# Kernel tuning notes

Hardware: AMD Instinct MI355X
Metric: run time of the kernel (lower is better)

The kernel has to match this reference:

```python
"""One layer of a bidirectional hybrid encoder trunk with parallel head groups.

Layer (pre-RMSNorm, plain residual adds):
  x = x + 1/2 * SwiGLU_1(RMSNorm(x))                      # macaron half-step FFN
  h = RMSNorm(x); z = h @ W_in                             # one combined input projection
  z -> [q | k | v | g] (retention head group) and [p] (pooling channel groups)
  retention: rotary q/k, bidirectional multi-scale decay, chunkwise recurrent form,
             per-head RMS norm, swish(g) output gate
  pooling  : 4 channel groups, centred mean over 2/4/8/16 positions minus self,
             per-group linear map, per-channel scale
  x = x + concat(retention, pooling) @ W_out               # one output projection
  x = x + 1/2 * SwiGLU_2(RMSNorm(x))                      # macaron half-step FFN
Final RMSNorm.

Inputs: x (BATCH, SEQ, D_MODEL) float32, positions (BATCH, SEQ) int32, per-layer
weights stacked over DEPTH. Output: (BATCH, SEQ, D_MODEL).
"""
import jax, jax.numpy as jnp
from jax import lax

D_MODEL = 4096
BATCH = 1
SEQ = 16384
DEPTH = 1

MIX_DIM = D_MODEL
RET_DIM = MIX_DIM // 2
POOL_DIM = MIX_DIM - RET_DIM
RET_HEADS = 8
RET_HEAD_DIM = RET_DIM // RET_HEADS
POOL_WINDOWS = (2, 4, 8, 16)
POOL_GROUPS = len(POOL_WINDOWS)
POOL_GROUP_DIM = POOL_DIM // POOL_GROUPS
PROJ_DIM = 4 * RET_DIM + POOL_DIM
D_FF = ((8 * D_MODEL // 3 + 255) // 256) * 256
CHUNK = 128
ROPE_BASE = 10000.0
EPS = 1e-6


def _rmsnorm(x, gain):
    xf = x.astype(jnp.float32)
    y = xf * lax.rsqrt(jnp.mean(xf * xf, axis=-1, keepdims=True) + EPS)
    return (y * gain.astype(jnp.float32)).astype(x.dtype)


def _swiglu(h, w_gate, w_up, w_down):
    return (jax.nn.silu(h @ w_gate) * (h @ w_up)) @ w_down


def _rotary(t, positions):
    d = t.shape[-1]
    freqs = 1.0 / (ROPE_BASE ** (jnp.arange(0, d, 2, dtype=jnp.float32) / d))
    ang = positions.astype(jnp.float32)[..., None] * freqs
    cos = jnp.cos(ang)[:, :, None, :]
    sin = jnp.sin(ang)[:, :, None, :]
    tf = t.astype(jnp.float32)
    t1, t2 = tf[..., : d // 2], tf[..., d // 2:]
    return jnp.concatenate([t1 * cos - t2 * sin, t1 * sin + t2 * cos], axis=-1)


def _retention_one_direction(q, k, v, log_gamma, include_diag):
    '''Chunkwise retention sum_{m<=n} gamma^(n-m) (q_n . k_m) v_m.
    q, k, v: (B, H, S, D) float32; log_gamma: (H,) float32 (negative).
    include_diag=False drops the m == n term.'''
    b, h, s, d = q.shape
    n_chunks = s // CHUNK

    def to_chunks(t):
        return t.reshape(b, h, n_chunks, CHUNK, t.shape[-1]).transpose(2, 0, 1, 3, 4)

    idx = jnp.arange(CHUNK, dtype=jnp.float32)
    rel = idx[:, None] - idx[None, :]
    mask = (rel >= 0) if include_diag else (rel > 0)
    lg = log_gamma[:, None, None]
    intra_decay = jnp.where(mask[None], jnp.exp(jnp.where(mask[None], rel[None], 0.0) * lg), 0.0)
    q_decay = jnp.exp((idx + 1.0)[None, :] * log_gamma[:, None])[..., None]
    k_decay = jnp.exp((CHUNK - 1.0 - idx)[None, :] * log_gamma[:, None])[..., None]
    chunk_decay = jnp.exp(CHUNK * log_gamma)[:, None, None]

    def step(state, qkv):
        qc, kc, vc = qkv
        scores = jnp.einsum('bhid,bhjd->bhij', qc, kc) * intra_decay
        inner = jnp.einsum('bhij,bhje->bhie', scores, vc)
        cross = jnp.einsum('bhid,bhde->bhie', qc * q_decay, state)
        state = state * chunk_decay + jnp.einsum('bhjd,bhje->bhde', kc * k_decay, vc)
        return state, inner + cross

    state0 = jnp.zeros((b, h, d, v.shape[-1]), jnp.float32)
    _, out = lax.scan(step, state0, (to_chunks(q), to_chunks(k), to_chunks(v)))
    return out.transpose(1, 2, 0, 3, 4).reshape(b, h, s, v.shape[-1])


def _bidirectional_retention(q, k, v, logit_fwd, logit_bwd):
    lg_f = jax.nn.log_sigmoid(logit_fwd.astype(jnp.float32))
    lg_b = jax.nn.log_sigmoid(logit_bwd.astype(jnp.float32))
    out_f = _retention_one_direction(q, k, v, lg_f, True)
    flip = lambda t: t[:, :, ::-1]
    out_b = flip(_retention_one_direction(flip(q), flip(k), flip(v), lg_b, False))
    return out_f + out_b


def _centred_mean_minus_self(p, window):
    b, s, c = p.shape
    cs = jnp.concatenate([jnp.zeros((b, 1, c), p.dtype), jnp.cumsum(p, axis=1)], axis=1)
    lo = window // 2
    hi = window - 1 - lo
    n = jnp.arange(s)
    start = jnp.clip(n - lo, 0, s)
    end = jnp.clip(n + hi + 1, 0, s)
    total = cs[:, end] - cs[:, start]
    count = (end - start).astype(p.dtype)
    return total / count[None, :, None] - p


def setup_inputs(seed: int = 0) -> dict:
    key = jax.random.key(seed)
    ks = jax.random.split(key, 24)
    f32 = jnp.float32

    def nrm(k, shape, fan_in):
        return jax.random.normal(k, shape, f32) * (fan_in ** -0.5)

    def gain(k, shape):
        return 1.0 + 0.02 * jax.random.normal(k, shape, f32)

    hh = jnp.arange(RET_HEADS, dtype=f32)
    gamma = 1.0 - jnp.exp2(-5.0 - hh)
    base_logit = jnp.log(gamma) - jnp.log1p(-gamma)

    x = jax.random.normal(ks[0], (BATCH, SEQ, D_MODEL), f32)
    positions = jnp.broadcast_to(jnp.arange(SEQ, dtype=jnp.int32)[None, :], (BATCH, SEQ))
    return {
        'x': x,
        'positions': positions,
        'ffn1_norm': gain(ks[1], (DEPTH, D_MODEL)),
        'ffn1_w_gate': nrm(ks[2], (DEPTH, D_MODEL, D_FF), D_MODEL),
        'ffn1_w_up': nrm(ks[3], (DEPTH, D_MODEL, D_FF), D_MODEL),
        'ffn1_w_down': nrm(ks[4], (DEPTH, D_FF, D_MODEL), D_FF),
        'mix_norm': gain(ks[5], (DEPTH, D_MODEL)),
        'w_in': nrm(ks[6], (DEPTH, D_MODEL, PROJ_DIM), D_MODEL),
        'ret_decay_fwd': base_logit[None] + 0.1 * jax.random.normal(ks[7], (DEPTH, RET_HEADS), f32),
        'ret_decay_bwd': base_logit[None] + 0.1 * jax.random.normal(ks[8], (DEPTH, RET_HEADS), f32),
        'ret_head_norm': gain(ks[9], (DEPTH, RET_DIM)),
        'pool_w': nrm(ks[10], (DEPTH, POOL_GROUPS, POOL_GROUP_DIM, POOL_GROUP_DIM), POOL_GROUP_DIM),
        'pool_scale': gain(ks[11], (DEPTH, POOL_DIM)),
        'w_out': nrm(ks[12], (DEPTH, MIX_DIM, D_MODEL), MIX_DIM),
        'ffn2_norm': gain(ks[13], (DEPTH, D_MODEL)),
        'ffn2_w_gate': nrm(ks[14], (DEPTH, D_MODEL, D_FF), D_MODEL),
        'ffn2_w_up': nrm(ks[15], (DEPTH, D_MODEL, D_FF), D_MODEL),
        'ffn2_w_down': nrm(ks[16], (DEPTH, D_FF, D_MODEL), D_FF),
        'final_norm': gain(ks[17], (D_MODEL,)),
    }


def reference(x, positions, ffn1_norm, ffn1_w_gate, ffn1_w_up, ffn1_w_down, mix_norm, w_in,
              ret_decay_fwd, ret_decay_bwd, ret_head_norm, pool_w, pool_scale, w_out,
              ffn2_norm, ffn2_w_gate, ffn2_w_up, ffn2_w_down, final_norm):
    b, s, _ = x.shape
    for layer in range(DEPTH):
        x = x + 0.5 * _swiglu(_rmsnorm(x, ffn1_norm[layer]), ffn1_w_gate[layer],
                              ffn1_w_up[layer], ffn1_w_down[layer])

        h = _rmsnorm(x, mix_norm[layer])
        z = h @ w_in[layer]
        q, k, v, g, p = jnp.split(z, [RET_DIM, 2 * RET_DIM, 3 * RET_DIM, 4 * RET_DIM], axis=-1)

        q = _rotary(q.reshape(b, s, RET_HEADS, RET_HEAD_DIM), positions)
        k = _rotary(k.reshape(b, s, RET_HEADS, RET_HEAD_DIM), positions) * (RET_HEAD_DIM ** -0.5)
        v = v.reshape(b, s, RET_HEADS, RET_HEAD_DIM).astype(jnp.float32)
        ret = _bidirectional_retention(q.transpose(0, 2, 1, 3), k.transpose(0, 2, 1, 3),
                                       v.transpose(0, 2, 1, 3),
                                       ret_decay_fwd[layer], ret_decay_bwd[layer])
        ret = ret.transpose(0, 2, 1, 3)
        ret = ret * lax.rsqrt(jnp.mean(ret * ret, axis=-1, keepdims=True) + EPS)
        ret = ret.reshape(b, s, RET_DIM) * ret_head_norm[layer].astype(jnp.float32)
        ret = (ret * jax.nn.silu(g.astype(jnp.float32))).astype(x.dtype)

        pf = p.astype(jnp.float32).reshape(b, s, POOL_GROUPS, POOL_GROUP_DIM)
        pooled = jnp.stack([_centred_mean_minus_self(pf[:, :, gi], w)
                            for gi, w in enumerate(POOL_WINDOWS)], axis=2)
        pool_out = jnp.einsum('bsgc,gcd->bsgd', pooled, pool_w[layer].astype(jnp.float32))
        pool_out = (pool_out.reshape(b, s, POOL_DIM) * pool_scale[layer].astype(jnp.float32)).astype(x.dtype)

        x = x + jnp.concatenate([ret, pool_out], axis=-1) @ w_out[layer]

        x = x + 0.5 * _swiglu(_rmsnorm(x, ffn2_norm[layer]), ffn2_w_gate[layer],
                              ffn2_w_up[layer], ffn2_w_down[layer])
    return _rmsnorm(x, final_norm)
```

## Files before the change

kernel.hip:

```cpp
#include <hip/hip_runtime.h>
#include <cstdio>
#include <cstdint>

namespace pg8 {
#define PG8_LAS __attribute__((address_space(3)))
typedef unsigned short bf16_t;
typedef short bf16x8 __attribute__((ext_vector_type(8)));
typedef float f32x4 __attribute__((ext_vector_type(4)));
typedef unsigned u32x4 __attribute__((ext_vector_type(4)));
constexpr int BM = 256, BK = 64, HALF = 128, HTB = HALF * BK * 2  , STAGE_BYTES = 8 * HTB, NXCD = 8, WGM = 8;

__host__ __device__ __forceinline__ int lds_byte(int r, int c) { const int st = (r >> 4) * 2 + (c >> 5), rr = r & 15, cc = c & 31, ob = rr * 64 + cc * 2; return st * 1024 + (ob ^ (((ob >> 9) & 1) << 5)); }
__host__ __device__ __forceinline__ void stage_rc(int b, int& R, int& C) { const int st = b / 1024, sb = b % 1024, swz = sb ^ (((sb >> 9) & 1) << 5); R = (st >> 1) * 16 + swz / 64; C = (st & 1) * 32 + (swz % 64) / 2; }
__host__ __device__ __forceinline__ int perm32(int rho) { const int n = rho >> 4, i = rho & 15; return 8 * (i >> 2) + 4 * n + (i & 3); }

struct Unit { int pm, pn, z; };
struct Gemm { const bf16_t* A; const bf16_t* Bt; int lda, ldb, K; };

struct SchedGrid {
    int nM, nN, nwg, G, c; size_t astep, bstep;
    __device__ __forceinline__ void init(int nM_, int nN_, int G_, int c_, int lda, int ldb) { nM = nM_; nN = nN_; nwg = nM * nN; G = G_; c = c_; astep = (size_t)BM * lda * 2; bstep = (size_t)BM * ldb * 2; }
    __device__ __forceinline__ bool next(int i, Unit& u) const {
        const long L = (long)i * G + c; if (L >= nwg) return false;
        int wgid = (int)L; { const int q = nwg / NXCD, r = nwg % NXCD, xcd = wgid % NXCD, off = wgid / NXCD; wgid = (xcd < r ? xcd * (q + 1) : r * (q + 1) + (xcd - r) * q) + off; }
// ... 80 lines not shown
        cur = nxt; cA = nA; cB = nB; ++ui;
        if (wr == 1) PG8_BAR;
    }
    PG8_WAIT_V(0);
    PG8_BAR;
#undef PG8_SA
#undef PG8_SB
#undef PG8_STAGE
#undef PG8_LDA
#undef PG8_LDB
#undef PG8_MMA
#undef PG8_WAIT_V
#undef PG8_WAIT_L
#undef PG8_BAR
#undef PG8_SCHED
}
}

constexpr int NWAVES = 8;
constexpr int S_ = 16384, DM = 4096, FF = 11008, PROJ = 10240, RD = 2048, NH = 8, HD = 256, CH = 256, NCH = S_ / CH, PD = 2048;
constexpr float EPS = 1e-6f;
constexpr int KCAT = 768;

constexpr size_t MiB = 1u << 20;
constexpr size_t WS_CTL = 0, CTL_ZERO_BYTES = 1 * MiB;
constexpr size_t WS_TAB = 1 * MiB;
constexpr size_t WS_CS = 2 * MiB;
constexpr size_t WS_WPOOL = 18 * MiB;
constexpr size_t WS_WIN = 20 * MiB, WS_WOUT = 100 * MiB, WS_WGU2 = 132 * MiB, WS_WD2 = 304 * MiB;
constexpr size_t WS_XB = 390 * MiB;
constexpr size_t WS_WGU1 = 518 * MiB, WS_WD1 = 690 * MiB, WS_ACT = 776 * MiB;
constexpr size_t WS_QROW = 518 * MiB, WS_KROW = 582 * MiB, WS_KDT = 646 * MiB  , WS_GS = 774 * MiB, WS_PB = 838 * MiB, WS_POOLED = 902 * MiB;
constexpr size_t WS_ACAT = 966 * MiB, WS_BCAT = 1158 * MiB, WS_END = 1350 * MiB;
constexpr size_t WS_X2B = 518 * MiB;
static_assert(WS_WIN + (size_t)PROJ * DM * 2 <= WS_WOUT && WS_WOUT + (size_t)DM * DM * 2 <= WS_WGU2 && WS_WGU2 + (size_t)2 * FF * DM * 2 <= WS_WD2 && WS_WD2 + (size_t)DM * FF * 2 <= WS_XB, "weights map");
static_assert(WS_XB + (size_t)S_ * DM * 2 <= WS_WGU1 && WS_WGU1 + (size_t)2 * FF * DM * 2 <= WS_WD1 && WS_WD1 + (size_t)DM * FF * 2 <= WS_ACT && WS_ACT + (size_t)S_ * FF * 2 <= WS_END, "ffn map");
static_assert(WS_ACAT + (size_t)NH * S_ * KCAT * 2 <= WS_BCAT && WS_BCAT + (size_t)NH * NCH * HD * KCAT * 2 <= WS_END && WS_POOLED + (size_t)S_ * PD * 2 <= WS_ACAT, "mixer map");
constexpr int CW_BAR = 4096;
constexpr int CW_RSQ = 16384;

constexpr int RING_OFF = 0, RING_BYTES = 131072;
constexpr int LDS_BYTES = 147456;
constexpr int EPI_SCR_OFF = 135168;
constexpr int MISC_OFF = LDS_BYTES - 256;
constexpr int TR_LD = 65, TR_BYTES = 64 * TR_LD * 4;
static_assert(NWAVES * TR_BYTES <= EPI_SCR_OFF + 4096 && EPI_SCR_OFF + 4096 <= MISC_OFF, "LDS map");

#define GAS __attribute__((address_space(1)))
#define LAS __attribute__((address_space(3)))
typedef unsigned short bf16;
typedef unsigned v4u __attribute__((ext_vector_type(4)));
typedef unsigned v2u __attribute__((ext_vector_type(2)));
typedef float f32x4 __attribute__((ext_vector_type(4)));
typedef GAS unsigned gu32;
#define RLX_AGENT __ATOMIC_RELAXED, __HIP_MEMORY_SCOPE_AGENT
#define LDS_WAIT() asm volatile("s_waitcnt lgkmcnt(0)" ::: "memory")
#define VM_WAIT() asm volatile("s_waitcnt vmcnt(0)" ::: "memory")
__device__ __forceinline__ unsigned f2bf(float f) { unsigned u = __builtin_bit_cast(unsigned, f); return (u + 0x7fffu + ((u >> 16) & 1u)) >> 16; }
__device__ __forceinline__ unsigned pk2(float lo, float hi) { return pg8::cvt_pk_bf16(lo, hi); }
__device__ __forceinline__ float bf2f(unsigned h) { return __builtin_bit_cast(float, h << 16); }
__device__ __forceinline__ float fast_exp2(float x) { return __builtin_amdgcn_exp2f(x); }
__device__ __forceinline__ float silu_f(float x) { return x * __builtin_amdgcn_rcpf(1.0f + fast_exp2(-1.4426950408889634f * x)); }
__device__ __forceinline__ float log2_sigmoid(float x) { return -log1pf(expf(-x)) * 1.4426950408889634f; }

#define XB_TMO      128
#define XB_XCNT(j)  (256  + 64 * (j))
#define XB_XSUB(j)  (1280 + 64 * (j))
// ... 53 lines not shown
            asm volatile("s_waitcnt vmcnt(0)" ::: "memory");
        } else {
            XB_SPIN(xb_ld(&bar[XB_XGEN(b.x)]) == gen, bar);
            __builtin_amdgcn_fence(__ATOMIC_ACQUIRE, "agent");
            asm volatile("s_waitcnt vmcnt(0)" ::: "memory");
        }
    }
    __syncthreads();
}

using pg8::Unit;
typedef pg8::f32x4 accv;

__device__ __forceinline__ v4u pack8(const accv& v0, const accv& v1) { v4u w; w.x = pk2(v0[0], v0[1]); w.y = pk2(v0[2], v0[3]); w.z = pk2(v1[0], v1[1]); w.w = pk2(v1[2], v1[3]); return w; }

struct EpiGateUp {
    static constexpr bool PERM = true;
    const float* rowsq; bf16* act;
    __device__ __forceinline__ void operator()(const accv (&acc)[2][2][4][2], const Unit& u, int wr, int wc, int fr, int fq) const {
        const int row0 = u.pm * 256 + wr * 64 + fr, col0 = u.pn * 128 + wc * 32 + 8 * fq;
#pragma unroll
        for (int ai = 0; ai < 2; ++ai)
#pragma unroll
            for (int m = 0; m < 4; ++m) { const int row = row0 + ai * 128 + m * 16; const float rs = 1.0f / sqrtf(rowsq[row] * (1.0f / DM) + EPS);
                accv o[2];
#pragma unroll
                for (int n = 0; n < 2; ++n)
#pragma unroll
                    for (int j = 0; j < 4; ++j) { const float g = acc[ai][0][m][n][j] * rs, up = acc[ai][1][m][n][j] * rs; o[n][j] = silu_f(g) * up; }
                *(v4u*)(act + (size_t)row * FF + col0) = pack8(o[0], o[1]); }
    }
};

struct EpiResid {
    static constexpr bool PERM = true;
    const float* xold; float* xnew; bf16* xb; float* rowsq; float scale;
    __device__ __forceinline__ void operator()(const accv (&acc)[2][2][4][2], const Unit& u, int wr, int wc, int fr, int fq) const {
        const int row0 = u.pm * 256 + wr * 64 + fr, col0 = u.pn * 256 + wc * 32 + 8 * fq;
#pragma unroll
        for (int ai = 0; ai < 2; ++ai)
#pragma unroll
            for (int m = 0; m < 4; ++m) { const int row = row0 + ai * 128 + m * 16; const size_t off = (size_t)row * DM + col0; float ss = 0.f;
#pragma unroll
                for (int bj = 0; bj < 2; ++bj) { accv v[2];
#pragma unroll
                    for (int n = 0; n < 2; ++n) { const accv xo = *(const accv*)(xold + off + bj * 128 + 4 * n); v[n] = xo + acc[ai][bj][m][n] * scale;
                        *(accv*)(xnew + off + bj * 128 + 4 * n) = v[n]; ss += (v[n][0] * v[n][0] + v[n][1] * v[n][1]) + (v[n][2] * v[n][2] + v[n][3] * v[n][3]); }
                    if (xb) *(v4u*)(xb + off + bj * 128) = pack8(v[0], v[1]); }
                ss += __shfl_xor(ss, 16); ss += __shfl_xor(ss, 32);
                if (fq == 0) atomicAdd(rowsq + row, ss);
                asm volatile("" ::: "memory"); }
    }
};

struct EpiZ {
    static constexpr bool PERM = true;
    const float* rowsq; const float* cs; const float* l2tab;
    bf16 *qrow, *krow, *kdt, *gs, *pb, *acat, *bcat;
    __device__ __forceinline__ void operator()(const accv (&acc)[2][2][4][2], const Unit& u, int wr, int wc, int fr, int fq) const {
        const int type = u.pn >> 3, h = u.pn & 7, c = u.pm;
        const int i0 = wr * 64 + fr, d1 = wc * 32 + 8 * fq;
        if (type <= 1) {
            const float l2a = l2tab[h], l2b = l2tab[8 + h];
#pragma unroll
            for (int ai = 0; ai < 2; ++ai)
#pragma unroll
                for (int m = 0; m < 4; ++m) { const int i = i0 + ai * 128 + m * 16, s = c * 256 + i;
                    const float rs = 1.0f / sqrtf(rowsq[s] * (1.0f / DM) + EPS);
                    const accv c0 = *(const accv*)(cs + (size_t)s * 128 + d1), c1 = *(const accv*)(cs + (size_t)s * 128 + d1 + 4);
                    const accv s0 = *(const accv*)(cs + (size_t)S_ * 128 + (size_t)s * 128 + d1), s1 = *(const accv*)(cs + (size_t)S_ * 128 + (size_t)s * 128 + d1 + 4);
                    accv r1[2], r2[2];
                    r1[0] = acc[ai][0][m][0] * c0 - acc[ai][1][m][0] * s0; r1[1] = acc[ai][0][m][1] * c1 - acc[ai][1][m][1] * s1;
                    r2[0] = acc[ai][0][m][0] * s0 + acc[ai][1][m][0] * c0; r2[1] = acc[ai][0][m][1] * s1 + acc[ai][1][m][1] * c1;
                    if (type == 0) {
                        const size_t o = (size_t)s * RD + h * 256 + d1;
                        *(v4u*)(qrow + o) = pack8(r1[0] * rs, r1[1] * rs); *(v4u*)(qrow + o + 128) = pack8(r2[0] * rs, r2[1] * rs);
                        const float sf = rs * fast_exp2(l2a * (float)(i + 1)), sb = rs * fast_exp2(l2b * (float)(CH - i));
                        const size_t oa = ((size_t)h * S_ + s) * KCAT + 256 + d1;
                        *(v4u*)(acat + oa) = pack8(r1[0] * sf, r1[1] * sf); *(v4u*)(acat + oa + 128) = pack8(r2[0] * sf, r2[1] * sf);
                        *(v4u*)(acat + oa + 256) = pack8(r1[0] * sb, r1[1] * sb); *(v4u*)(acat + oa + 384) = pack8(r2[0] * sb, r2[1] * sb);
                    } else {
                        const float rk = rs * 0.0625f;
                        const size_t o = (size_t)s * RD + h * 256 + d1;
                        *(v4u*)(krow + o) = pack8(r1[0] * rk, r1[1] * rk); *(v4u*)(krow + o + 128) = pack8(r2[0] * rk, r2[1] * rk);
// ... 128 lines not shown
                    *(v4u*)(mix + (size_t)(c * 256 + i) * DM + h * 256 + bj * 128 + e0) = pack8(acc[ai][bj][m][0] * rn * hn[bj][0] * g0, acc[ai][bj][m][1] * rn * hn[bj][1] * g1); } }
        asm volatile("s_waitcnt lgkmcnt(0)" ::: "memory"); __builtin_amdgcn_s_barrier(); asm volatile("" ::: "memory");
    }
};

struct SchedKV {
    int G, c;
    __device__ __forceinline__ bool next(int i, Unit& u) const { const int L = i * G + c; if (L >= NH * NCH * 2) return false; u.z = L & 1; u.pm = (L >> 1) & (NCH - 1); u.pn = L >> 7; return true; }
    __device__ __forceinline__ size_t a_off(const Unit& u) const { return ((size_t)(u.pn * NCH + u.pm) * 256 * KCAT) * 2; }
    __device__ __forceinline__ size_t b_off(const Unit& u) const { return ((size_t)u.z * RD * S_ + (size_t)u.pn * 256 * S_ + (size_t)u.pm * 256) * 2; }
};
struct SchedS {
    int G, c;
    __device__ __forceinline__ bool next(int i, Unit& u) const { const int L = i * G + c; if (L >= NH * NCH) return false; u.z = 0; u.pm = L & (NCH - 1); u.pn = L >> 6; return true; }
    __device__ __forceinline__ size_t a_off(const Unit& u) const { return ((size_t)u.pm * 256 * RD + (size_t)u.pn * 256) * 2; }
    __device__ __forceinline__ size_t b_off(const Unit& u) const { return a_off(u); }
};
struct SchedPool {
    int G, c;
    __device__ __forceinline__ bool next(int i, Unit& u) const { const int L = i * G + c; if (L >= NCH * 8) return false; u.z = 0; u.pn = L & 7; u.pm = L >> 3; return true; }
    __device__ __forceinline__ size_t a_off(const Unit& u) const { return ((size_t)u.pm * 256 * PD + (size_t)(u.pn >> 1) * 512) * 2; }
    __device__ __forceinline__ size_t b_off(const Unit& u) const { return ((size_t)u.pn * 256 * 512) * 2; }
};
struct SchedOut {
    int G, c;
    __device__ __forceinline__ bool next(int i, Unit& u) const { const int L = i * G + c; if (L >= NH * NCH) return false; u.z = 0; u.pm = L & (NCH - 1); u.pn = L >> 6; return true; }
    __device__ __forceinline__ size_t a_off(const Unit& u) const { return (((size_t)u.pn * S_ + (size_t)u.pm * 256) * KCAT) * 2; }
    __device__ __forceinline__ size_t b_off(const Unit& u) const { return ((size_t)(u.pn * NCH + u.pm) * 256 * KCAT) * 2; }
};

struct Frame {
    LAS unsigned char* lds;
    volatile LAS unsigned* MISC;
    gu32* ctl;
    int tid, lane, wave, G;
};

__device__ __forceinline__ float wave_sum(float v) {
#pragma unroll
    for (int o = 1; o < 64; o <<= 1) v += __shfl_xor(v, o);
    return v;
}

__device__ __forceinline__ void tr_item(const float* __restrict__ W, int K, int N, const float* __restrict__ gain, bf16* WT, int blk, int dblk, int doff, LAS float* scr, int item, int lane) {
    const int nblk = N / 64, kb = item / nblk, nb = item % nblk, k0 = 64 * kb, n0 = 64 * nb;
    const int lr = lane >> 4, lc = (lane & 15) * 4;
    f32x4 v[16];
#pragma unroll
    for (int i = 0; i < 16; ++i) v[i] = *(const f32x4*)(W + (size_t)(k0 + lr + 4 * i) * N + n0 + lc);
#pragma unroll
    for (int i = 0; i < 16; ++i) { const int kk = lr + 4 * i; const float gsc = gain ? gain[k0 + kk] : 1.0f; LAS float* d = scr + kk * TR_LD + lc;
        d[0] = v[i][0] * gsc; d[1] = v[i][1] * gsc; d[2] = v[i][2] * gsc; d[3] = v[i][3] * gsc; }
    LDS_WAIT(); asm volatile("" ::: "memory");
    const int cc = lane & 7;
    const int drow0 = (n0 / blk) * dblk + doff + (n0 % blk);
#pragma unroll
    for (int j = 0; j < 8; ++j) { const int n = (lane >> 3) + 8 * j; const LAS float* s = scr + (8 * cc) * TR_LD + n;
        v4u o; o.x = pk2(s[0 * TR_LD], s[1 * TR_LD]); o.y = pk2(s[2 * TR_LD], s[3 * TR_LD]); o.z = pk2(s[4 * TR_LD], s[5 * TR_LD]); o.w = pk2(s[6 * TR_LD], s[7 * TR_LD]);
        *(v4u*)(WT + (size_t)(drow0 + n) * K + k0 + 8 * cc) = o; }
    LDS_WAIT(); asm volatile("" ::: "memory");
}
__device__ __forceinline__ void tr_matrix(Frame& F, const float* W, int K, int N, const float* gain, bf16* WT, int blk, int dblk, int doff) {
    LAS float* scr = (LAS float*)(F.lds + F.wave * TR_BYTES);
    const int gw = blockIdx.x * NWAVES + F.wave, NGW = F.G * NWAVES, nitems = (K / 64) * (N / 64);
    for (int it = gw; it < nitems; it += NGW) tr_item(W, K, N, gain, WT, blk, dblk, doff, scr, it, F.lane);
}

struct Args { const float* in[19]; const int* pos; float* out; unsigned char* ws; int ph_lo, ph_hi; };
static_assert(sizeof(Args) == 19 * 8 + 8 + 8 + 8 + 8, "Args has no padding");

enum { IN_X = 0, IN_POS = 1, IN_F1N = 2, IN_F1G = 3, IN_F1U = 4, IN_F1D = 5, IN_MIXN = 6, IN_WIN = 7, IN_DECF = 8, IN_DECB = 9, IN_HNORM = 10, IN_POOLW = 11, IN_PSCALE = 12,
       IN_WOUT = 13, IN_F2N = 14, IN_F2G = 15, IN_F2U = 16, IN_F2D = 17, IN_FINN = 18 };
constexpr int NPHASE = 11;
#ifndef MK_PHASE_MASK
#define MK_PHASE_MASK 0x7ff
#endif

__global__ void __launch_bounds__(NWAVES * 64, 2) fwd_kernel(Args args) {
    extern __shared__ __attribute__((aligned(16))) unsigned char lds[];
    Frame F;
    F.lds = (LAS unsigned char*)lds;
    F.MISC = (volatile LAS unsigned*)(F.lds + MISC_OFF);
    F.tid = threadIdx.x; F.lane = F.tid & 63; F.wave = __builtin_amdgcn_readfirstlane(F.tid >> 6);
    F.G = gridDim.x;
    unsigned char* ws = args.ws;
    F.ctl = (gu32*)(ws + WS_CTL);
    if (F.tid < 64) F.MISC[F.tid] = 0u;
    __syncthreads();
    XcdBarrier bar = xcd_barrier_post((unsigned*)(F.ctl + CW_BAR), F.MISC + 8);
    const int lo = args.ph_lo, hi = args.ph_hi;
#define IN(k) (lo <= (k) && (k) < hi)
#define PHON(k) (((MK_PHASE_MASK) >> (k)) & 1)
#define SEAM(k) do { if (IN(k) && IN((k) + 1)) xcd_barrier(bar); } while (0)
    float* rsq = (float*)(ws + WS_CTL) + CW_RSQ;
    const float* x = args.in[IN_X]; float* xres = args.out;
    bf16* xb = (bf16*)(ws + WS_XB);
    const int gw = blockIdx.x * NWAVES + F.wave, NGW = F.G * NWAVES;
    const int gt = blockIdx.x * (NWAVES * 64) + F.tid, NGT = F.G * NWAVES * 64;

    if (PHON(0) && IN(0)) {
        tr_matrix(F, args.in[IN_F1G], DM, FF, args.in[IN_F1N], (bf16*)(ws + WS_WGU1), 128, 256, 0);
        tr_matrix(F, args.in[IN_F1U], DM, FF, args.in[IN_F1N], (bf16*)(ws + WS_WGU1), 128, 256, 128);
        tr_matrix(F, args.in[IN_F1D], FF, DM, nullptr, (bf16*)(ws + WS_WD1), DM, 0, 0);
        tr_matrix(F, args.in[IN_WIN], DM, PROJ, args.in[IN_MIXN], (bf16*)(ws + WS_WIN), PROJ, 0, 0);
        tr_matrix(F, args.in[IN_WOUT], DM, DM, nullptr, (bf16*)(ws + WS_WOUT), DM, 0, 0);
        tr_matrix(F, args.in[IN_F2G], DM, FF, args.in[IN_F2N], (bf16*)(ws + WS_WGU2), 128, 256, 0);
        tr_matrix(F, args.in[IN_F2U], DM, FF, args.in[IN_F2N], (bf16*)(ws + WS_WGU2), 128, 256, 128);
        tr_matrix(F, args.in[IN_F2D], FF, DM, nullptr, (bf16*)(ws + WS_WD2), DM, 0, 0);
#pragma unroll 1
        for (int g = 0; g < 4; ++g) tr_matrix(F, args.in[IN_POOLW] + (size_t)g * 512 * 512, 512, 512, nullptr, (bf16*)(ws + WS_WPOOL) + (size_t)g * 512 * 512, 512, 0, 0);
        for (int m = gw; m < S_; m += NGW) {
            const f32x4* xr = (const f32x4*)(x + (size_t)m * DM) + F.lane; float ss = 0.f;
#pragma unroll
            for (int j = 0; j < 16; j += 2) { const f32x4 a = xr[64 * j], b = xr[64 * (j + 1)];
                ss += (a[0] * a[0] + a[1] * a[1]) + (a[2] * a[2] + a[3] * a[3]) + (b[0] * b[0] + b[1] * b[1]) + (b[2] * b[2] + b[3] * b[3]);
                v2u pa, pbv; pa.x = pk2(a[0], a[1]); pa.y = pk2(a[2], a[3]); pbv.x = pk2(b[0], b[1]); pbv.y = pk2(b[2], b[3]);
                *((v2u*)(xb + (size_t)m * DM) + F.lane + 64 * j) = pa; *((v2u*)(xb + (size_t)m * DM) + F.lane + 64 * (j + 1)) = pbv; }
            ss = wave_sum(ss);
            if (F.lane == 0) rsq[m] = ss;
        }
        if (gt < 16) ((float*)(ws + WS_TAB))[gt] = log2_sigmoid((gt < 8 ? args.in[IN_DECF] : args.in[IN_DECB])[gt & 7]);
        float* cst = (float*)(ws + WS_CS);
        for (int t = gt; t < S_ * 128; t += NGT) { const int s = t >> 7, i = t & 127;
            const float pw = (float)pow(10000.0, (double)((float)i * (1.0f / 128.0f))); const float fr = 1.0f / pw;
            const float ang = (float)args.pos[s] * fr;
            const double rev = (double)ang * 0.15915494309189533577; const float fr_rev = (float)(rev - rint(rev));
            cst[t] = __builtin_amdgcn_cosf(fr_rev); cst[(size_t)S_ * 128 + t] = __builtin_amdgcn_sinf(fr_rev); }
    }
    SEAM(0);

    if (PHON(1) && IN(1)) {
        pg8::Gemm g{xb, (const bf16*)(ws + WS_WGU1), DM, DM, DM}; pg8::SchedGrid S; S.init(S_ / 256, 2 * FF / 256, F.G, (int)blockIdx.x, DM, DM);
        EpiGateUp E{rsq, (bf16*)(ws + WS_ACT)};
        pg8::gemm_phase(F.lds + RING_OFF, g, S, E);
    }
    SEAM(1);
    if (PHON(2) && IN(2)) {
        pg8::Gemm g{(const bf16*)(ws + WS_ACT), (const bf16*)(ws + WS_WD1), FF, FF, FF}; pg8::SchedGrid S; S.init(S_ / 256, DM / 256, F.G, (int)blockIdx.x, FF, FF);
        EpiResid E{x, xres, xb, rsq + S_, 0.5f};
        pg8::gemm_phase(F.lds + RING_OFF, g, S, E);
    }
    SEAM(2);
    if (PHON(3) && IN(3)) {
        pg8::Gemm g{xb, (const bf16*)(ws + WS_WIN), DM, DM, DM}; pg8::SchedGrid S; S.init(S_ / 256, PROJ / 256, F.G, (int)blockIdx.x, DM, DM);
        EpiZ E{rsq + S_, (const float*)(ws + WS_CS), (const float*)(ws + WS_TAB), (bf16*)(ws + WS_QROW), (bf16*)(ws + WS_KROW), (bf16*)(ws + WS_KDT), (bf16*)(ws + WS_GS), (bf16*)(ws + WS_PB),
               (bf16*)(ws + WS_ACAT), (bf16*)(ws + WS_BCAT)};
        pg8::gemm_phase(F.lds + RING_OFF, g, S, E);
    }
    SEAM(3);
    if (PHON(4) && IN(4)) {
#ifndef NO_P4A
        {   const bf16* pbuf = (const bf16*)(ws + WS_PB); bf16* pooled = (bf16*)(ws + WS_POOLED);
            for (int t = gt; t < S_ * (PD / 8); t += NGT) { const int s = t >> 8, cv = t & 255, grp = cv >> 6; const int w = 2 << grp, wl = w >> 1;
                int st = s - wl; st = st < 0 ? 0 : st; int en = s + (w - 1 - wl) + 1; en = en > S_ ? S_ : en;
                float a[8];
#pragma unroll
                for (int j = 0; j < 8; ++j) a[j] = 0.f;
                for (int r = st; r < en; ++r) { const v4u pv = *(const v4u*)(pbuf + (size_t)r * PD + cv * 8);
                    a[0] += bf2f(pv.x & 0xffffu); a[1] += bf2f(pv.x >> 16); a[2] += bf2f(pv.y & 0xffffu); a[3] += bf2f(pv.y >> 16);
                    a[4] += bf2f(pv.z & 0xffffu); a[5] += bf2f(pv.z >> 16); a[6] += bf2f(pv.w & 0xffffu); a[7] += bf2f(pv.w >> 16); }
                const v4u sv = *(const v4u*)(pbuf + (size_t)s * PD + cv * 8); const float inv = 1.0f / (float)(en - st);
                v4u o; o.x = pk2(a[0] * inv - bf2f(sv.x & 0xffffu), a[1] * inv - bf2f(sv.x >> 16)); o.y = pk2(a[2] * inv - bf2f(sv.y & 0xffffu), a[3] * inv - bf2f(sv.y >> 16));
                o.z = pk2(a[4] * inv - bf2f(sv.z & 0xffffu), a[5] * inv - bf2f(sv.z >> 16)); o.w = pk2(a[6] * inv - bf2f(sv.w & 0xffffu), a[7] * inv - bf2f(sv.w >> 16));
                *(v4u*)(pooled + (size_t)s * PD + cv * 8) = o; }
            VM_WAIT(); __syncthreads();
        }
#endif
#ifndef NO_P4B
        {   pg8::Gemm g{(const bf16*)(ws + WS_BCAT), (const bf16*)(ws + WS_KDT), KCAT, S_, CH}; SchedKV S{F.G, (int)blockIdx.x};
            EpiKV E{(bf16*)(ws + WS_BCAT)};
            pg8::gemm_phase(F.lds + RING_OFF, g, S, E); }
#endif
#ifndef NO_P4C
        {   pg8::Gemm g{(const bf16*)(ws + WS_QROW), (const bf16*)(ws + WS_KROW), RD, RD, HD}; SchedS S{F.G, (int)blockIdx.x};
            EpiS E{(const float*)(ws + WS_TAB), (bf16*)(ws + WS_ACAT)};
            pg8::gemm_phase(F.lds + RING_OFF, g, S, E); }
#endif
    }
    SEAM(4);
    if (PHON(5) && IN(5)) {
        {   bf16* bcat = (bf16*)(ws + WS_BCAT);
            for (int t = gt; t < 2 * NH * HD * (HD / 8); t += NGT) { const int dir = t >> 16, rem = t & 65535, h = rem >> 13, e = (rem >> 5) & 255, dv = rem & 31;
                const float l2 = ((const float*)(ws + WS_TAB))[dir * 8 + h]; const float dC = fast_exp2(l2 * (float)CH);
                bf16* p0 = bcat + ((size_t)(h * NCH) * 256 + e) * KCAT + 256 + 256 * dir + dv * 8; const size_t cstep = (size_t)256 * KCAT;
                float run[8];
#pragma unroll
                for (int j = 0; j < 8; ++j) run[j] = 0.f;
#pragma unroll 1
                for (int cb = 0; cb < NCH; cb += 8) { v4u kv[8];
#pragma unroll
                    for (int q = 0; q < 8; ++q) { const int c = dir ? (NCH - 1 - (cb + q)) : (cb + q); kv[q] = *(const v4u*)(p0 + (size_t)c * cstep); }
#pragma unroll
                    for (int q = 0; q < 8; ++q) { const int c = dir ? (NCH - 1 - (cb + q)) : (cb + q);
                        v4u o; o.x = pk2(run[0], run[1]); o.y = pk2(run[2], run[3]); o.z = pk2(run[4], run[5]); o.w = pk2(run[6], run[7]);
                        *(v4u*)(p0 + (size_t)c * cstep) = o;
                        run[0] = run[0] * dC + bf2f(kv[q].x & 0xffffu); run[1] = run[1] * dC + bf2f(kv[q].x >> 16); run[2] = run[2] * dC + bf2f(kv[q].y & 0xffffu); run[3] = run[3] * dC + bf2f(kv[q].y >> 16);
                        run[4] = run[4] * dC + bf2f(kv[q].z & 0xffffu); run[5] = run[5] * dC + bf2f(kv[q].z >> 16); run[6] = run[6] * dC + bf2f(kv[q].w & 0xffffu); run[7] = run[7] * dC + bf2f(kv[q].w >> 16); } } }
            VM_WAIT(); __syncthreads();
        }
        {   pg8::Gemm g{(const bf16*)(ws + WS_POOLED), (const bf16*)(ws + WS_WPOOL), PD, 512, 512}; SchedPool S{F.G, (int)blockIdx.x};
            EpiPool E{args.in[IN_PSCALE], xb};
            pg8::gemm_phase(F.lds + RING_OFF, g, S, E); }
    }
    SEAM(5);
    if (PHON(6) && IN(6)) {
        pg8::Gemm g{(const bf16*)(ws + WS_ACAT), (const bf16*)(ws + WS_BCAT), KCAT, KCAT, KCAT}; SchedOut S{F.G, (int)blockIdx.x};
        EpiOut E{args.in[IN_HNORM], (const bf16*)(ws + WS_GS), xb, (LAS float*)(F.lds + EPI_SCR_OFF)};
        pg8::gemm_phase(F.lds + RING_OFF, g, S, E);
    }
    SEAM(6);
    if (PHON(7) && IN(7)) {
        pg8::Gemm g{xb, (const bf16*)(ws + WS_WOUT), DM, DM, DM}; pg8::SchedGrid S; S.init(S_ / 256, DM / 256, F.G, (int)blockIdx.x, DM, DM);
        EpiResid E{xres, xres, (bf16*)(ws + WS_X2B), rsq + 2 * S_, 1.0f};
        pg8::gemm_phase(F.lds + RING_OFF, g, S, E);
    }
    SEAM(7);
    if (PHON(8) && IN(8)) {
        pg8::Gemm g{(const bf16*)(ws + WS_X2B), (const bf16*)(ws + WS_WGU2), DM, DM, DM}; pg8::SchedGrid S; S.init(S_ / 256, 2 * FF / 256, F.G, (int)blockIdx.x, DM, DM);
        EpiGateUp E{rsq + 2 * S_, (bf16*)(ws + WS_ACT)};
        pg8::gemm_phase(F.lds + RING_OFF, g, S, E);
    }
    SEAM(8);
    if (PHON(9) && IN(9)) {
        pg8::Gemm g{(const bf16*)(ws + WS_ACT), (const bf16*)(ws + WS_WD2), FF, FF, FF}; pg8::SchedGrid S; S.init(S_ / 256, DM / 256, F.G, (int)blockIdx.x, FF, FF);
        EpiResid E{xres, xres, nullptr, rsq + 3 * S_, 0.5f};
        pg8::gemm_phase(F.lds + RING_OFF, g, S, E);
    }
    SEAM(9);
    if (PHON(10) && IN(10)) {
        const float* fn = args.in[IN_FINN];
        const unsigned tmo = __hip_atomic_load((unsigned*)(F.ctl + CW_BAR) + XB_TMO, RLX_AGENT);
        for (int m = gw; m < S_; m += NGW) { f32x4* xr = (f32x4*)(xres + (size_t)m * DM) + F.lane; float rs = 1.0f / sqrtf(rsq[3 * S_ + m] * (1.0f / DM) + EPS);
            if (tmo) rs = __builtin_nanf("");
#pragma unroll
            for (int j = 0; j < 16; ++j) { const f32x4 a = xr[64 * j]; const f32x4 gn = *((const f32x4*)fn + F.lane + 64 * j); xr[64 * j] = a * rs * gn; } }
    }
#undef IN
#undef SEAM
}

#ifndef MK_N_LAUNCHES
#define MK_N_LAUNCHES 1
#endif
extern "C" void kernel_launch(void* const* d_in, const int* in_sizes, int n_in, void* d_out, int out_size, void* d_ws, size_t ws_size, hipStream_t stream) {
    static int grid = 0;
    if (grid == 0) {
        if (n_in != 19 || in_sizes[0] != S_ * DM || out_size != S_ * DM || ws_size < WS_END) { fprintf(stderr, "kernel_launch: unexpected shapes (n_in %d, in0 %d, out %d, ws %zu); nothing launched\n", n_in, n_in > 0 ? in_sizes[0] : -1, out_size, ws_size); grid = -1; return; }
        int dev = 0, cus = 0, per_cu = 0;
        if (hipGetDevice(&dev) != hipSuccess || hipDeviceGetAttribute(&cus, hipDeviceAttributeMultiprocessorCount, dev) != hipSuccess) { fprintf(stderr, "kernel_launch: device query failed\n"); grid = -1; return; }
        if (hipFuncSetAttribute((const void*)fwd_kernel, hipFuncAttributeMaxDynamicSharedMemorySize, LDS_BYTES) != hipSuccess) { fprintf(stderr, "kernel_launch: hipFuncSetAttribute failed\n"); grid = -1; return; }
        if (hipOccupancyMaxActiveBlocksPerMultiprocessor(&per_cu, (const void*)fwd_kernel, NWAVES * 64, LDS_BYTES) != hipSuccess || per_cu < 1) { fprintf(stderr, "kernel_launch: occupancy query reports %d workgroups per CU\n", per_cu); per_cu = 1; }
        (void)hipGetLastError();
        grid = cus;
    }
    if (grid < 0) return;
    if (hipMemsetAsync((char*)d_ws + WS_CTL, 0, CTL_ZERO_BYTES, stream) != hipSuccess) { fprintf(stderr, "kernel_launch: memset failed\n"); return; }
    Args a{};
    for (int i = 0; i < 19; ++i) a.in[i] = (const float*)d_in[i];
    a.pos = (const int*)d_in[IN_POS]; a.out = (float*)d_out; a.ws = (unsigned char*)d_ws;
#if MK_N_LAUNCHES == 1
    a.ph_lo = 0; a.ph_hi = NPHASE;
    hipLaunchKernelGGL(fwd_kernel, dim3(grid), dim3(NWAVES * 64), LDS_BYTES, stream, a);
#else
    for (int p = 0; p < NPHASE; ++p) { a.ph_lo = p; a.ph_hi = p + 1; hipLaunchKernelGGL(fwd_kernel, dim3(grid), dim3(NWAVES * 64), LDS_BYTES, stream, a); }
#endif
    const hipError_t le = hipPeekAtLastError();
    if (le != hipSuccess) fprintf(stderr, "kernel_launch: launch failed: %s\n", hipGetErrorName(le));
}
```

Measured before the change: 9.820 ms.

## Keep the residual stream in bf16 workspace and drop the fp32 residual round trips

Result: faster. 9.600 ms (-2.2%).

```diff
diff --git a/kernel.hip b/kernel.hip
--- a/kernel.hip
+++ b/kernel.hip
@@ -136,7 +136,7 @@
 constexpr size_t WS_WGU1 = 518 * MiB, WS_WD1 = 690 * MiB, WS_ACT = 776 * MiB;
 constexpr size_t WS_QROW = 518 * MiB, WS_KROW = 582 * MiB, WS_KDT = 646 * MiB  , WS_GS = 774 * MiB, WS_PB = 838 * MiB, WS_POOLED = 902 * MiB;
 constexpr size_t WS_ACAT = 966 * MiB, WS_BCAT = 1158 * MiB, WS_END = 1350 * MiB;
-constexpr size_t WS_X2B = 518 * MiB;
+constexpr size_t WS_MIX = 1350 * MiB, WS_END2 = 1478 * MiB;
 static_assert(WS_WIN + (size_t)PROJ * DM * 2 <= WS_WOUT && WS_WOUT + (size_t)DM * DM * 2 <= WS_WGU2 && WS_WGU2 + (size_t)2 * FF * DM * 2 <= WS_WD2 && WS_WD2 + (size_t)DM * FF * 2 <= WS_XB, "weights map");
 static_assert(WS_XB + (size_t)S_ * DM * 2 <= WS_WGU1 && WS_WGU1 + (size_t)2 * FF * DM * 2 <= WS_WD1 && WS_WD1 + (size_t)DM * FF * 2 <= WS_ACT && WS_ACT + (size_t)S_ * FF * 2 <= WS_END, "ffn map");
 static_assert(WS_ACAT + (size_t)NH * S_ * KCAT * 2 <= WS_BCAT && WS_BCAT + (size_t)NH * NCH * HD * KCAT * 2 <= WS_END && WS_POOLED + (size_t)S_ * PD * 2 <= WS_ACAT, "mixer map");
@@ -256,24 +256,32 @@
     }
 };
 
+__device__ __forceinline__ void unpack8(const v4u& w, accv& a, accv& b) { a[0] = bf2f(w.x & 0xffffu); a[1] = bf2f(w.x >> 16); a[2] = bf2f(w.y & 0xffffu); a[3] = bf2f(w.y >> 16);
+    b[0] = bf2f(w.z & 0xffffu); b[1] = bf2f(w.z >> 16); b[2] = bf2f(w.w & 0xffffu); b[3] = bf2f(w.w >> 16); }
 struct EpiResid {
     static constexpr bool PERM = true;
-    const float* xold; float* xnew; bf16* xb; float* rowsq; float scale;
+    bf16* xs; float* rowsq; float scale;
     __device__ __forceinline__ void operator()(const accv (&acc)[2][2][4][2], const Unit& u, int wr, int wc, int fr, int fq) const {
         const int row0 = u.pm * 256 + wr * 64 + fr, col0 = u.pn * 256 + wc * 32 + 8 * fq;
+        v4u xo[2][4][2];
 #pragma unroll
         for (int ai = 0; ai < 2; ++ai)
 #pragma unroll
+            for (int m = 0; m < 4; ++m)
+#pragma unroll
+                for (int bj = 0; bj < 2; ++bj) xo[ai][m][bj] = *(const v4u*)(xs + (size_t)(row0 + ai * 128 + m * 16) * DM + col0 + bj * 128);
+        asm volatile("" ::: "memory");
+#pragma unroll
+        for (int ai = 0; ai < 2; ++ai)
+#pragma unroll
             for (int m = 0; m < 4; ++m) { const int row = row0 + ai * 128 + m * 16; const size_t off = (size_t)row * DM + col0; float ss = 0.f;
 #pragma unroll
-                for (int bj = 0; bj < 2; ++bj) { accv v[2];
-#pragma unroll
-                    for (int n = 0; n < 2; ++n) { const accv xo = *(const accv*)(xold + off + bj * 128 + 4 * n); v[n] = xo + acc[ai][bj][m][n] * scale;
-                        *(accv*)(xnew + off + bj * 128 + 4 * n) = v[n]; ss += (v[n][0] * v[n][0] + v[n][1] * v[n][1]) + (v[n][2] * v[n][2] + v[n][3] * v[n][3]); }
-                    if (xb) *(v4u*)(xb + off + bj * 128) = pack8(v[0], v[1]); }
+                for (int bj = 0; bj < 2; ++bj) { accv v0, v1; unpack8(xo[ai][m][bj], v0, v1);
+                    v0 = v0 + acc[ai][bj][m][0] * scale; v1 = v1 + acc[ai][bj][m][1] * scale;
+                    ss += (v0[0] * v0[0] + v0[1] * v0[1]) + (v0[2] * v0[2] + v0[3] * v0[3]) + (v1[0] * v1[0] + v1[1] * v1[1]) + (v1[2] * v1[2] + v1[3] * v1[3]);
+                    *(v4u*)(xs + off + bj * 128) = pack8(v0, v1); }
                 ss += __shfl_xor(ss, 16); ss += __shfl_xor(ss, 32);
-                if (fq == 0) atomicAdd(rowsq + row, ss);
-                asm volatile("" ::: "memory"); }
+                if (fq == 0) atomicAdd(rowsq + row, ss); }
     }
 };
 
@@ -468,7 +476,6 @@
 struct Frame {
     LAS unsigned char* lds;
     volatile LAS unsigned* MISC;
-    gu32* ctl;
     int tid, lane, wave, G;
 };
 
@@ -508,9 +515,19 @@
 enum { IN_X = 0, IN_POS = 1, IN_F1N = 2, IN_F1G = 3, IN_F1U = 4, IN_F1D = 5, IN_MIXN = 6, IN_WIN = 7, IN_DECF = 8, IN_DECB = 9, IN_HNORM = 10, IN_POOLW = 11, IN_PSCALE = 12,
        IN_WOUT = 13, IN_F2N = 14, IN_F2G = 15, IN_F2U = 16, IN_F2D = 17, IN_FINN = 18 };
 constexpr int NPHASE = 11;
+#ifndef MK_DUP
+#define MK_DUP (-1)
+#endif
 #ifndef MK_PHASE_MASK
 #define MK_PHASE_MASK 0x7ff
 #endif
+
+typedef const __attribute__((address_space(4))) Args* KArgs;
+__device__ __forceinline__ KArgs kargs() { KArgs p = (KArgs)__builtin_amdgcn_kernarg_segment_ptr(); asm volatile("" : "+s"(p)); return p; }
+#define GP(T, p) ((T*)(GAS T*)(p))
+__device__ __forceinline__ void grid_sync(Frame& F) {
+    KArgs ap = kargs(); XcdBarrier b; b.bar = (unsigned*)(GP(unsigned char, ap->ws) + WS_CTL) + CW_BAR; b.x = xb_xcc_id(); b.st = F.MISC + 8; xcd_barrier(b);
+}
 
 __global__ void __launch_bounds__(NWAVES * 64, 2) fwd_kernel(Args args) {
     extern __shared__ __attribute__((aligned(16))) unsigned char lds[];
@@ -519,32 +536,87 @@
     F.MISC = (volatile LAS unsigned*)(F.lds + MISC_OFF);
     F.tid = threadIdx.x; F.lane = F.tid & 63; F.wave = __builtin_amdgcn_readfirstlane(F.tid >> 6);
     F.G = gridDim.x;
-    unsigned char* ws = args.ws;
-    F.ctl = (gu32*)(ws + WS_CTL);
     if (F.tid < 64) F.MISC[F.tid] = 0u;
     __syncthreads();
-    XcdBarrier bar = xcd_barrier_post((unsigned*)(F.ctl + CW_BAR), F.MISC + 8);
+    { KArgs ap = kargs(); (void)xcd_barrier_post((unsigned*)(GP(unsigned char, ap->ws) + WS_CTL) + CW_BAR, F.MISC + 8); }
     const int lo = args.ph_lo, hi = args.ph_hi;
 #define IN(k) (lo <= (k) && (k) < hi)
 #define PHON(k) (((MK_PHASE_MASK) >> (k)) & 1)
-#define SEAM(k) do { if (IN(k) && IN((k) + 1)) xcd_barrier(bar); } while (0)
-    float* rsq = (float*)(ws + WS_CTL) + CW_RSQ;
-    const float* x = args.in[IN_X]; float* xres = args.out;
-    bf16* xb = (bf16*)(ws + WS_XB);
+#define SEAM(k) do { if (IN(k) && IN((k) + 1)) grid_sync(F); } while (0)
+#if MK_DUP == 0
+#define RL0 for (int rep = 0; rep < 2; ++rep)
+#else
+#define RL0 if (const int rep = 0; true)
+#endif
+#if MK_DUP == 1
+#define RL1 for (int rep = 0; rep < 2; ++rep)
+#else
+#define RL1 if (const int rep = 0; true)
+#endif
+#if MK_DUP == 2
+#define RL2 for (int rep = 0; rep < 2; ++rep)
+#else
+#define RL2 if (const int rep = 0; true)
+#endif
+#if MK_DUP == 3
+#define RL3 for (int rep = 0; rep < 2; ++rep)
+#else
+#define RL3 if (const int rep = 0; true)
+#endif
+#if MK_DUP == 4
+#define RL4 for (int rep = 0; rep < 2; ++rep)
+#else
+#define RL4 if (const int rep = 0; true)
+#endif
+#if MK_DUP == 5
+#define RL5 for (int rep = 0; rep < 2; ++rep)
+#else
+#define RL5 if (const int rep = 0; true)
+#endif
+#if MK_DUP == 6
+#define RL6 for (int rep = 0; rep < 2; ++rep)
+#else
+#define RL6 if (const int rep = 0; true)
+#endif
+#if MK_DUP == 7
+#define RL7 for (int rep = 0; rep < 2; ++rep)
+#else
+#define RL7 if (const int rep = 0; true)
+#endif
+#if MK_DUP == 8
+#define RL8 for (int rep = 0; rep < 2; ++rep)
+#else
+#define RL8 if (const int rep = 0; true)
+#endif
+#if MK_DUP == 9
+#define RL9 for (int rep = 0; rep < 2; ++rep)
+#else
+#define RL9 if (const int rep = 0; true)
+#endif
+#if MK_DUP == 10
+#define RL10 for (int rep = 0; rep < 2; ++rep)
+#else
+#define RL10 if (const int rep = 0; true)
+#endif
+#define PHASE(k) if (PHON(k) && IN(k)) RL##k
+#define PHASE_ENV KArgs ap = kargs(); unsigned char* ws = GP(unsigned char, ap->ws); float* rsq = (float*)(ws + WS_CTL) + CW_RSQ; float* xres = GP(float, ap->out); bf16* xb = (bf16*)(ws + WS_XB); \
+    float* const dum_rs = (float*)(ws + WS_TAB + 65536); (void)rsq; (void)xres; (void)xb; (void)dum_rs; if (rep) grid_sync(F)
+#define AIN(k) GP(const float, ap->in[k])
     const int gw = blockIdx.x * NWAVES + F.wave, NGW = F.G * NWAVES;
     const int gt = blockIdx.x * (NWAVES * 64) + F.tid, NGT = F.G * NWAVES * 64;
 
-    if (PHON(0) && IN(0)) {
-        tr_matrix(F, args.in[IN_F1G], DM, FF, args.in[IN_F1N], (bf16*)(ws + WS_WGU1), 128, 256, 0);
-        tr_matrix(F, args.in[IN_F1U], DM, FF, args.in[IN_F1N], (bf16*)(ws + WS_WGU1), 128, 256, 128);
-        tr_matrix(F, args.in[IN_F1D], FF, DM, nullptr, (bf16*)(ws + WS_WD1), DM, 0, 0);
-        tr_matrix(F, args.in[IN_WIN], DM, PROJ, args.in[IN_MIXN], (bf16*)(ws + WS_WIN), PROJ, 0, 0);
-        tr_matrix(F, args.in[IN_WOUT], DM, DM, nullptr, (bf16*)(ws + WS_WOUT), DM, 0, 0);
-        tr_matrix(F, args.in[IN_F2G], DM, FF, args.in[IN_F2N], (bf16*)(ws + WS_WGU2), 128, 256, 0);
-        tr_matrix(F, args.in[IN_F2U], DM, FF, args.in[IN_F2N], (bf16*)(ws + WS_WGU2), 128, 256, 128);
-        tr_matrix(F, args.in[IN_F2D], FF, DM, nullptr, (bf16*)(ws + WS_WD2), DM, 0, 0);
+    PHASE(0) { PHASE_ENV;
+        tr_matrix(F, AIN(IN_F1G), DM, FF, AIN(IN_F1N), (bf16*)(ws + WS_WGU1), 128, 256, 0);
+        tr_matrix(F, AIN(IN_F1U), DM, FF, AIN(IN_F1N), (bf16*)(ws + WS_WGU1), 128, 256, 128);
+        tr_matrix(F, AIN(IN_F1D), FF, DM, nullptr, (bf16*)(ws + WS_WD1), DM, 0, 0);
+        tr_matrix(F, AIN(IN_WIN), DM, PROJ, AIN(IN_MIXN), (bf16*)(ws + WS_WIN), PROJ, 0, 0);
+        tr_matrix(F, AIN(IN_WOUT), DM, DM, nullptr, (bf16*)(ws + WS_WOUT), DM, 0, 0);
+        tr_matrix(F, AIN(IN_F2G), DM, FF, AIN(IN_F2N), (bf16*)(ws + WS_WGU2), 128, 256, 0);
+        tr_matrix(F, AIN(IN_F2U), DM, FF, AIN(IN_F2N), (bf16*)(ws + WS_WGU2), 128, 256, 128);
+        tr_matrix(F, AIN(IN_F2D), FF, DM, nullptr, (bf16*)(ws + WS_WD2), DM, 0, 0);
 #pragma unroll 1
-        for (int g = 0; g < 4; ++g) tr_matrix(F, args.in[IN_POOLW] + (size_t)g * 512 * 512, 512, 512, nullptr, (bf16*)(ws + WS_WPOOL) + (size_t)g * 512 * 512, 512, 0, 0);
+        for (int g = 0; g < 4; ++g) tr_matrix(F, AIN(IN_POOLW) + (size_t)g * 512 * 512, 512, 512, nullptr, (bf16*)(ws + WS_WPOOL) + (size_t)g * 512 * 512, 512, 0, 0);
+        const float* x = AIN(IN_X);
         for (int m = gw; m < S_; m += NGW) {
             const f32x4* xr = (const f32x4*)(x + (size_t)m * DM) + F.lane; float ss = 0.f;
 #pragma unroll
@@ -555,37 +627,36 @@
             ss = wave_sum(ss);
             if (F.lane == 0) rsq[m] = ss;
         }
-        if (gt < 16) ((float*)(ws + WS_TAB))[gt] = log2_sigmoid((gt < 8 ? args.in[IN_DECF] : args.in[IN_DECB])[gt & 7]);
-        float* cst = (float*)(ws + WS_CS);
+        if (gt < 16) ((float*)(ws + WS_TAB))[gt] = log2_sigmoid((gt < 8 ? AIN(IN_DECF) : AIN(IN_DECB))[gt & 7]);
+        float* cst = (float*)(ws + WS_CS); const int* pos = GP(const int, ap->pos);
         for (int t = gt; t < S_ * 128; t += NGT) { const int s = t >> 7, i = t & 127;
             const float pw = (float)pow(10000.0, (double)((float)i * (1.0f / 128.0f))); const float fr = 1.0f / pw;
-            const float ang = (float)args.pos[s] * fr;
+            const float ang = (float)pos[s] * fr;
             const double rev = (double)ang * 0.15915494309189533577; const float fr_rev = (float)(rev - rint(rev));
             cst[t] = __builtin_amdgcn_cosf(fr_rev); cst[(size_t)S_ * 128 + t] = __builtin_amdgcn_sinf(fr_rev); }
     }
     SEAM(0);
 
-    if (PHON(1) && IN(1)) {
+    PHASE(1) { PHASE_ENV;
         pg8::Gemm g{xb, (const bf16*)(ws + WS_WGU1), DM, DM, DM}; pg8::SchedGrid S; S.init(S_ / 256, 2 * FF / 256, F.G, (int)blockIdx.x, DM, DM);
         EpiGateUp E{rsq, (bf16*)(ws + WS_ACT)};
         pg8::gemm_phase(F.lds + RING_OFF, g, S, E);
     }
     SEAM(1);
-    if (PHON(2) && IN(2)) {
+    PHASE(2) { PHASE_ENV;
         pg8::Gemm g{(const bf16*)(ws + WS_ACT), (const bf16*)(ws + WS_WD1), FF, FF, FF}; pg8::SchedGrid S; S.init(S_ / 256, DM / 256, F.G, (int)blockIdx.x, FF, FF);
-        EpiResid E{x, xres, xb, rsq + S_, 0.5f};
+        EpiResid E{rep ? (bf16*)(ws + WS_ACAT) : xb, rep ? dum_rs : rsq + S_, 0.5f};
         pg8::gemm_phase(F.lds + RING_OFF, g, S, E);
     }
     SEAM(2);
-    if (PHON(3) && IN(3)) {
+    PHASE(3) { PHASE_ENV;
         pg8::Gemm g{xb, (const bf16*)(ws + WS_WIN), DM, DM, DM}; pg8::SchedGrid S; S.init(S_ / 256, PROJ / 256, F.G, (int)blockIdx.x, DM, DM);
         EpiZ E{rsq + S_, (const float*)(ws + WS_CS), (const float*)(ws + WS_TAB), (bf16*)(ws + WS_QROW), (bf16*)(ws + WS_KROW), (bf16*)(ws + WS_KDT), (bf16*)(ws + WS_GS), (bf16*)(ws + WS_PB),
                (bf16*)(ws + WS_ACAT), (bf16*)(ws + WS_BCAT)};
         pg8::gemm_phase(F.lds + RING_OFF, g, S, E);
     }
     SEAM(3);
-    if (PHON(4) && IN(4)) {
-#ifndef NO_P4A
+    PHASE(4) { PHASE_ENV;
         {   const bf16* pbuf = (const bf16*)(ws + WS_PB); bf16* pooled = (bf16*)(ws + WS_POOLED);
             for (int t = gt; t < S_ * (PD / 8); t += NGT) { const int s = t >> 8, cv = t & 255, grp = cv >> 6; const int w = 2 << grp, wl = w >> 1;
                 int st = s - wl; st = st < 0 ? 0 : st; int en = s + (w - 1 - wl) + 1; en = en > S_ ? S_ : en;
@@ -601,21 +672,16 @@
                 *(v4u*)(pooled + (size_t)s * PD + cv * 8) = o; }
             VM_WAIT(); __syncthreads();
         }
-#endif
-#ifndef NO_P4B
         {   pg8::Gemm g{(const bf16*)(ws + WS_BCAT), (const bf16*)(ws + WS_KDT), KCAT, S_, CH}; SchedKV S{F.G, (int)blockIdx.x};
             EpiKV E{(bf16*)(ws + WS_BCAT)};
             pg8::gemm_phase(F.lds + RING_OFF, g, S, E); }
-#endif
-#ifndef NO_P4C
         {   pg8::Gemm g{(const bf16*)(ws + WS_QROW), (const bf16*)(ws + WS_KROW), RD, RD, HD}; SchedS S{F.G, (int)blockIdx.x};
             EpiS E{(const float*)(ws + WS_TAB), (bf16*)(ws + WS_ACAT)};
             pg8::gemm_phase(F.lds + RING_OFF, g, S, E); }
-#endif
     }
     SEAM(4);
-    if (PHON(5) && IN(5)) {
-        {   bf16* bcat = (bf16*)(ws + WS_BCAT);
+    PHASE(5) { PHASE_ENV;
+        if (!rep) {   bf16* bcat = (bf16*)(ws + WS_BCAT);
             for (int t = gt; t < 2 * NH * HD * (HD / 8); t += NGT) { const int dir = t >> 16, rem = t & 65535, h = rem >> 13, e = (rem >> 5) & 255, dv = rem & 31;
                 const float l2 = ((const float*)(ws + WS_TAB))[dir * 8 + h]; const float dC = fast_exp2(l2 * (float)CH);
                 bf16* p0 = bcat + ((size_t)(h * NCH) * 256 + e) * KCAT + 256 + 256 * dir + dv * 8; const size_t cstep = (size_t)256 * KCAT;
@@ -635,41 +701,44 @@
             VM_WAIT(); __syncthreads();
         }
         {   pg8::Gemm g{(const bf16*)(ws + WS_POOLED), (const bf16*)(ws + WS_WPOOL), PD, 512, 512}; SchedPool S{F.G, (int)blockIdx.x};
-            EpiPool E{args.in[IN_PSCALE], xb};
+            EpiPool E{AIN(IN_PSCALE), (bf16*)(ws + WS_MIX)};
             pg8::gemm_phase(F.lds + RING_OFF, g, S, E); }
     }
     SEAM(5);
-    if (PHON(6) && IN(6)) {
+    PHASE(6) { PHASE_ENV;
         pg8::Gemm g{(const bf16*)(ws + WS_ACAT), (const bf16*)(ws + WS_BCAT), KCAT, KCAT, KCAT}; SchedOut S{F.G, (int)blockIdx.x};
-        EpiOut E{args.in[IN_HNORM], (const bf16*)(ws + WS_GS), xb, (LAS float*)(F.lds + EPI_SCR_OFF)};
+        EpiOut E{AIN(IN_HNORM), (const bf16*)(ws + WS_GS), (bf16*)(ws + WS_MIX), (LAS float*)(F.lds + EPI_SCR_OFF)};
         pg8::gemm_phase(F.lds + RING_OFF, g, S, E);
     }
     SEAM(6);
-    if (PHON(7) && IN(7)) {
-        pg8::Gemm g{xb, (const bf16*)(ws + WS_WOUT), DM, DM, DM}; pg8::SchedGrid S; S.init(S_ / 256, DM / 256, F.G, (int)blockIdx.x, DM, DM);
-        EpiResid E{xres, xres, (bf16*)(ws + WS_X2B), rsq + 2 * S_, 1.0f};
+    PHASE(7) { PHASE_ENV;
+        pg8::Gemm g{(const bf16*)(ws + WS_MIX), (const bf16*)(ws + WS_WOUT), DM, DM, DM}; pg8::SchedGrid S; S.init(S_ / 256, DM / 256, F.G, (int)blockIdx.x, DM, DM);
+        EpiResid E{rep ? (bf16*)(ws + WS_ACAT) : xb, rep ? dum_rs : rsq + 2 * S_, 1.0f};
         pg8::gemm_phase(F.lds + RING_OFF, g, S, E);
     }
     SEAM(7);
-    if (PHON(8) && IN(8)) {
-        pg8::Gemm g{(const bf16*)(ws + WS_X2B), (const bf16*)(ws + WS_WGU2), DM, DM, DM}; pg8::SchedGrid S; S.init(S_ / 256, 2 * FF / 256, F.G, (int)blockIdx.x, DM, DM);
+    PHASE(8) { PHASE_ENV;
+        pg8::Gemm g{xb, (const bf16*)(ws + WS_WGU2), DM, DM, DM}; pg8::SchedGrid S; S.init(S_ / 256, 2 * FF / 256, F.G, (int)blockIdx.x, DM, DM);
         EpiGateUp E{rsq + 2 * S_, (bf16*)(ws + WS_ACT)};
         pg8::gemm_phase(F.lds + RING_OFF, g, S, E);
     }
     SEAM(8);
-    if (PHON(9) && IN(9)) {
+    PHASE(9) { PHASE_ENV;
         pg8::Gemm g{(const bf16*)(ws + WS_ACT), (const bf16*)(ws + WS_WD2), FF, FF, FF}; pg8::SchedGrid S; S.init(S_ / 256, DM / 256, F.G, (int)blockIdx.x, FF, FF);
-        EpiResid E{xres, xres, nullptr, rsq + 3 * S_, 0.5f};
+        EpiResid E{rep ? (bf16*)(ws + WS_WGU1) : xb, rep ? dum_rs : rsq + 3 * S_, 0.5f};
         pg8::gemm_phase(F.lds + RING_OFF, g, S, E);
     }
     SEAM(9);
-    if (PHON(10) && IN(10)) {
-        const float* fn = args.in[IN_FINN];
-        const unsigned tmo = __hip_atomic_load((unsigned*)(F.ctl + CW_BAR) + XB_TMO, RLX_AGENT);
-        for (int m = gw; m < S_; m += NGW) { f32x4* xr = (f32x4*)(xres + (size_t)m * DM) + F.lane; float rs = 1.0f / sqrtf(rsq[3 * S_ + m] * (1.0f / DM) + EPS);
+    PHASE(10) { PHASE_ENV;
+        const float* fn = AIN(IN_FINN);
+        const unsigned tmo = __hip_atomic_load((unsigned*)(ws + WS_CTL) + CW_BAR + XB_TMO, RLX_AGENT);
+        for (int m = gw; m < S_; m += NGW) { float rs = 1.0f / sqrtf(rsq[3 * S_ + m] * (1.0f / DM) + EPS);
             if (tmo) rs = __builtin_nanf("");
-#pragma unroll
-            for (int j = 0; j < 16; ++j) { const f32x4 a = xr[64 * j]; const f32x4 gn = *((const f32x4*)fn + F.lane + 64 * j); xr[64 * j] = a * rs * gn; } }
+            const v4u* xr = (const v4u*)(xb + (size_t)m * DM) + F.lane; f32x4* orow = (f32x4*)(xres + (size_t)m * DM);
+#pragma unroll
+            for (int j = 0; j < 8; ++j) { const v4u w = xr[64 * j]; accv a, b; unpack8(w, a, b);
+                const f32x4 g0 = *((const f32x4*)fn + 2 * (F.lane + 64 * j)), g1 = *((const f32x4*)fn + 2 * (F.lane + 64 * j) + 1);
+                orow[2 * (F.lane + 64 * j)] = a * rs * g0; orow[2 * (F.lane + 64 * j) + 1] = b * rs * g1; } }
     }
 #undef IN
 #undef SEAM
@@ -681,7 +750,7 @@
 extern "C" void kernel_launch(void* const* d_in, const int* in_sizes, int n_in, void* d_out, int out_size, void* d_ws, size_t ws_size, hipStream_t stream) {
     static int grid = 0;
     if (grid == 0) {
-        if (n_in != 19 || in_sizes[0] != S_ * DM || out_size != S_ * DM || ws_size < WS_END) { fprintf(stderr, "kernel_launch: unexpected shapes (n_in %d, in0 %d, out %d, ws %zu); nothing launched\n", n_in, n_in > 0 ? in_sizes[0] : -1, out_size, ws_size); grid = -1; return; }
+        if (n_in != 19 || in_sizes[0] != S_ * DM || out_size != S_ * DM || ws_size < WS_END2) { fprintf(stderr, "kernel_launch: unexpected shapes (n_in %d, in0 %d, out %d, ws %zu); nothing launched\n", n_in, n_in > 0 ? in_sizes[0] : -1, out_size, ws_size); grid = -1; return; }
         int dev = 0, cus = 0, per_cu = 0;
         if (hipGetDevice(&dev) != hipSuccess || hipDeviceGetAttribute(&cus, hipDeviceAttributeMultiprocessorCount, dev) != hipSuccess) { fprintf(stderr, "kernel_launch: device query failed\n"); grid = -1; return; }
         if (hipFuncSetAttribute((const void*)fwd_kernel, hipFuncAttributeMaxDynamicSharedMemorySize, LDS_BYTES) != hipSuccess) { fprintf(stderr, "kernel_launch: hipFuncSetAttribute failed\n"); grid = -1; return; }
```
